# Performance work log

Hardware: AMD Instinct MI355X
Metric: run time of the kernel (lower is better)

Reference implementation:

```python
"""Two-layer hybrid decoder trunk: parallel causal multi-scale pooling mixer + multi-head latent attention,
merged by per-channel sigmoid gates (Griffin-style), followed by a dense SwiGLU FFN. 16 learned meta tokens
are prepended before layer 0 and dropped from the output.

Inputs:  x (BATCH, SEQ, D_MODEL) float32 plus learned parameters (per-layer tensors stacked on a leading DEPTH axis).
Output:  (BATCH, SEQ, D_MODEL).
"""
import jax, jax.numpy as jnp
from jax import lax

D_MODEL = 1024
BATCH = 16
SEQ = 2048
DEPTH = 2

N_META = 16
POOL_WINDOWS = (2, 4, 8, 16)
POOL_GROUP = 128
POOL_WIDTH = POOL_GROUP * len(POOL_WINDOWS)
N_HEADS = 16
QK_NOPE = 64
QK_ROPE = 32
V_DIM = 64
Q_RANK = 256
KV_RANK = 128
QK_DIM = QK_NOPE + QK_ROPE
ATT_WIDTH = N_HEADS * V_DIM
SM_SCALE = QK_DIM ** -0.5
ROPE_THETA = 10000.0
Q_BLOCK = 128
D_FF = -(-8 * D_MODEL // (3 * 256)) * 256
NORM_EPS = 1e-6
MASK_VALUE = -1e30
D_IN = POOL_WIDTH + Q_RANK + KV_RANK + QK_ROPE + 2 * D_MODEL
IN_OFFSETS = (POOL_WIDTH,
              POOL_WIDTH + Q_RANK,
              POOL_WIDTH + Q_RANK + KV_RANK,
              POOL_WIDTH + Q_RANK + KV_RANK + QK_ROPE,
              POOL_WIDTH + Q_RANK + KV_RANK + QK_ROPE + D_MODEL)


def rmsnorm(x, g):
    xf = x.astype(jnp.float32)
    y = xf * lax.rsqrt(jnp.mean(xf * xf, axis=-1, keepdims=True) + NORM_EPS)
    return (y * g.astype(jnp.float32)).astype(x.dtype)


def rope_tables(length):
    inv = 1.0 / (ROPE_THETA ** (jnp.arange(0, QK_ROPE, 2, dtype=jnp.float32) / QK_ROPE))
    ang = jnp.arange(length, dtype=jnp.float32)[:, None] * inv[None, :]
    return jnp.cos(ang), jnp.sin(ang)


def apply_rope(x, cos, sin):
    xf = x.astype(jnp.float32)
    x1, x2 = jnp.split(xf, 2, axis=-1)
    out = jnp.concatenate([x1 * cos - x2 * sin, x1 * sin + x2 * cos], axis=-1)
    return out.astype(x.dtype)


def pool_mixer(u, pool_w, pool_scale):
    B, L, _ = u.shape
    cs = jnp.cumsum(u.astype(jnp.float32), axis=1)
    cs0 = jnp.concatenate([jnp.zeros((B, 1, POOL_WIDTH), jnp.float32), cs], axis=1)
    t = jnp.arange(L, dtype=jnp.float32)[:, None]
    groups = []
    for g, w in enumerate(POOL_WINDOWS):
        c = cs0[:, :, g * POOL_GROUP:(g + 1) * POOL_GROUP]
        prev = jnp.pad(c[:, :L + 1 - w], ((0, 0), (w, 0), (0, 0)))
        wsum = (c - prev)[:, 1:]
        count = jnp.minimum(t + 1.0, float(w))
        ug = u[:, :, g * POOL_GROUP:(g + 1) * POOL_GROUP].astype(jnp.float32)
        groups.append(wsum / count - ug)
    y = jnp.stack(groups, axis=2).astype(u.dtype)
    y = jnp.einsum('blgc,gcd->blgd', y, pool_w).reshape(B, L, POOL_WIDTH)
    return y * pool_scale


def mla_attention(q_nope, q_rope, k_nope, k_rope, v):
    L = q_nope.shape[1]
    outs = []
    for start in range(0, L, Q_BLOCK):
        end = min(start + Q_BLOCK, L)
        s = (jnp.einsum('bqhd,bkhd->bhqk', q_nope[:, start:end], k_nope[:, :end])
             + jnp.einsum('bqhr,bkr->bhqk', q_rope[:, start:end], k_rope[:, :end]))
        s = s.astype(jnp.float32) * SM_SCALE
        mask = jnp.arange(end)[None, :] <= jnp.arange(start, end)[:, None]
        s = jnp.where(mask[None, None], s, MASK_VALUE)
        p = jax.nn.softmax(s, axis=-1).astype(v.dtype)
        outs.append(jnp.einsum('bhqk,bkhd->bqhd', p, v[:, :end]))
    return jnp.concatenate(outs, axis=1)


def hybrid_layer(h, cos, sin, g_mix, w_in, pool_w, pool_scale, q_norm_g, kv_norm_g, w_uq, w_ukv,
                 w_pa, w_pb, w_o, g_ffn, w_gate, w_up, w_down):
    B, L, _ = h.shape
    hn = rmsnorm(h, g_mix)
    z = hn @ w_in
    u, c_q, c_kv, k_rope, gate_a, gate_b = jnp.split(z, IN_OFFSETS, axis=-1)
    a = pool_mixer(u, pool_w, pool_scale)
    q = (rmsnorm(c_q, q_norm_g) @ w_uq).reshape(B, L, N_HEADS, QK_DIM)
    q_nope, q_rope = q[..., :QK_NOPE], q[..., QK_NOPE:]
    q_rope = apply_rope(q_rope, cos[:, None, :], sin[:, None, :])
    kv = (rmsnorm(c_kv, kv_norm_g) @ w_ukv).reshape(B, L, N_HEADS, QK_NOPE + V_DIM)
    k_nope, v = kv[..., :QK_NOPE], kv[..., QK_NOPE:]
    k_rope = apply_rope(k_rope, cos, sin)
    b = mla_attention(q_nope, q_rope, k_nope, k_rope, v).reshape(B, L, ATT_WIDTH)
    merged = jax.nn.sigmoid(gate_a) * (a @ w_pa) + jax.nn.sigmoid(gate_b) * (b @ w_pb)
    h = h + merged @ w_o
    hn = rmsnorm(h, g_ffn)
    h = h + (jax.nn.silu(hn @ w_gate) * (hn @ w_up)) @ w_down
    return h


def setup_inputs(seed: int = 0) -> dict:
    key = jax.random.key(seed)
    ks = jax.random.split(key, 20)

    def w(k, shape, fan_in):
        return jax.random.normal(k, shape, jnp.float32) * (fan_in ** -0.5)

    def gain(k, shape):
        return 1.0 + 0.05 * jax.random.normal(k, shape, jnp.float32)

    return {
        "x": jax.random.normal(ks[0], (BATCH, SEQ, D_MODEL), jnp.float32),
        "meta_tokens": jax.random.normal(ks[1], (N_META, D_MODEL), jnp.float32),
        "norm_mix_g": gain(ks[2], (DEPTH, D_MODEL)),
        "w_in": w(ks[3], (DEPTH, D_MODEL, D_IN), D_MODEL),
        "pool_w": w(ks[4], (DEPTH, len(POOL_WINDOWS), POOL_GROUP, POOL_GROUP), POOL_GROUP),
        "pool_scale": gain(ks[5], (DEPTH, POOL_WIDTH)),
        "q_norm_g": gain(ks[6], (DEPTH, Q_RANK)),
        "kv_norm_g": gain(ks[7], (DEPTH, KV_RANK)),
        "w_uq": w(ks[8], (DEPTH, Q_RANK, N_HEADS * QK_DIM), Q_RANK),
        "w_ukv": w(ks[9], (DEPTH, KV_RANK, N_HEADS * (QK_NOPE + V_DIM)), KV_RANK),
        "w_pa": w(ks[10], (DEPTH, POOL_WIDTH, D_MODEL), POOL_WIDTH),
        "w_pb": w(ks[11], (DEPTH, ATT_WIDTH, D_MODEL), ATT_WIDTH),
        "w_o": w(ks[12], (DEPTH, D_MODEL, D_MODEL), D_MODEL),
        "norm_ffn_g": gain(ks[13], (DEPTH, D_MODEL)),
        "w_gate": w(ks[14], (DEPTH, D_MODEL, D_FF), D_MODEL),
        "w_up": w(ks[15], (DEPTH, D_MODEL, D_FF), D_MODEL),
        "w_down": w(ks[16], (DEPTH, D_FF, D_MODEL), D_FF),
        "final_norm_g": gain(ks[17], (D_MODEL,)),
    }


def reference(x, meta_tokens, norm_mix_g, w_in, pool_w, pool_scale, q_norm_g, kv_norm_g, w_uq, w_ukv,
              w_pa, w_pb, w_o, norm_ffn_g, w_gate, w_up, w_down, final_norm_g):
    B = x.shape[0]
    meta = jnp.broadcast_to(meta_tokens.astype(x.dtype)[None], (B, N_META, D_MODEL))
    h = jnp.concatenate([meta, x], axis=1)
    cos, sin = rope_tables(h.shape[1])
    for i in range(DEPTH):
        h = hybrid_layer(h, cos, sin, norm_mix_g[i], w_in[i], pool_w[i], pool_scale[i], q_norm_g[i],
                         kv_norm_g[i], w_uq[i], w_ukv[i], w_pa[i], w_pb[i], w_o[i], norm_ffn_g[i],
                         w_gate[i], w_up[i], w_down[i])
    return rmsnorm(h, final_norm_g)[:, N_META:]
```

## Files before the change

### kernel.hip

```cpp
#include <hip/hip_runtime.h>
#include <hip/hip_cooperative_groups.h>
#include <cstdio>
#include <cstdint>
#include <cmath>
namespace cg = cooperative_groups;
namespace pg8 {
#define PG8_LAS __attribute__((address_space(3)))
typedef unsigned short bf16_t;
typedef short bf16x8 __attribute__((ext_vector_type(8)));
typedef float f32x4 __attribute__((ext_vector_type(4)));
typedef unsigned u32x4 __attribute__((ext_vector_type(4)));
constexpr int BM = 256, BK = 64, HALF = 128, HTB = HALF * BK * 2  , STAGE_BYTES = 8 * HTB, NXCD = 8, WGM = 8;

__host__ __device__ __forceinline__ int lds_byte(int r, int c) { const int st = (r >> 4) * 2 + (c >> 5), rr = r & 15, cc = c & 31, ob = rr * 64 + cc * 2; return st * 1024 + (ob ^ (((ob >> 9) & 1) << 5)); }
__host__ __device__ __forceinline__ void stage_rc(int b, int& R, int& C) { const int st = b / 1024, sb = b % 1024, swz = sb ^ (((sb >> 9) & 1) << 5); R = (st >> 1) * 16 + swz / 64; C = (st & 1) * 32 + (swz % 64) / 2; }
__host__ __device__ __forceinline__ int perm32(int rho) { const int n = rho >> 4, i = rho & 15; return 8 * (i >> 2) + 4 * n + (i & 3); }

struct Unit { int pm, pn; };
struct Gemm { const bf16_t* A; const bf16_t* Bt; int M, N, K; };

struct StaticOrder {
    int nM, nN, nwg, G, c;
    __host__ __device__ void init(int M, int N, int G_, int c_) { nM = M / BM; nN = N / BM; nwg = nM * nN; G = G_; c = c_; }
    __host__ __device__ bool next(int i, Unit& u) const {
        const long L = (long)i * G + c; if (L >= nwg) return false;
        int wgid = (int)L; { const int q = nwg / NXCD, r = nwg % NXCD, xcd = wgid % NXCD, off = wgid / NXCD; wgid = (xcd < r ? xcd * (q + 1) : r * (q + 1) + (xcd - r) * q) + off; }
        const int nig = WGM * nN, gid = wgid / nig, fm = gid * WGM, gsz = (nM - fm) < WGM ? (nM - fm) : WGM;
        u.pm = fm + ((wgid % nig) % gsz); u.pn = (wgid % nig) / gsz; return true;
    }
    __device__ __forceinline__ void a_ready(const Unit&) const {}
    __device__ __forceinline__ void done(const Unit&) const {}
};

template <class Epi, class Sched, bool ALIGN_EPI = false, bool SP2 = false>
__device__ __forceinline__ void gemm_phase(PG8_LAS unsigned char* lds, const Gemm g, const Sched& S, const Epi& E) {
    int tid_ = threadIdx.x; asm volatile("" : "+v"(tid_));
    const int tid = tid_, wid = __builtin_amdgcn_readfirstlane(tid >> 6), lane = tid & 63, wr = wid >> 2, wc = wid & 3, fr = lane & 15, fq = lane >> 4;
    int K_ = g.K; asm volatile("" : "+s"(K_));
    const int K = K_, nt = K / BK;
    unsigned voffA[2], voffB[2];
#pragma unroll
    for (int i = 0; i < 2; ++i) { int R, C; stage_rc(tid * 16 + i * 8192, R, C); const int Rb = Epi::PERM ? ((R & ~31) + perm32(R & 31)) : R;
        voffA[i] = (unsigned)(R * K + C) * 2u; voffB[i] = (unsigned)(Rb * K + C) * 2u; }
    const size_t kstep = (size_t)(BK * 2);
    const size_t hstep = (size_t)HALF * K * 2;
    const size_t tstep = 2 * hstep;
    const unsigned ldsw = (unsigned)wid * 1024u;
    const int aoff = lds_byte(wr * 64 + fr, fq * 8), boff = lds_byte(wc * 32 + fr, fq * 8);
#define PG8_SA(b, h) (((b) * 2 + (h)) * HTB)
#define PG8_SB(b, h) ((4 + (b) * 2 + (h)) * HTB)
#define PG8_STAGE(bufoff, gbase, voff) do { _Pragma("unroll") for (int _i = 0; _i < 2; ++_i) \
        __builtin_amdgcn_global_load_lds((const unsigned*)((const char*)(gbase) + (voff)[_i]), (PG8_LAS unsigned*)(lds + (bufoff) + ldsw + _i * 8192), 16, 0, 0); } while (0)
#define PG8_LDA(dst, b, h) do { _Pragma("unroll") for (int m = 0; m < 4; ++m) _Pragma("unroll") for (int k = 0; k < 2; ++k) dst[m][k] = *(const PG8_LAS bf16x8*)(lds + PG8_SA(b, h) + aoff + m * 2048 + k * 1024); } while (0)
#define PG8_LDB(dst, b, h) do { _Pragma("unroll") for (int n = 0; n < 2; ++n) _Pragma("unroll") for (int k = 0; k < 2; ++k) dst[n][k] = *(const PG8_LAS bf16x8*)(lds + PG8_SB(b, h) + boff + n * 2048 + k * 1024); } while (0)
#define PG8_MMA(ai, bj, At, Bt) do { __builtin_amdgcn_s_setprio(1); _Pragma("unroll") for (int m = 0; m < 4; ++m) _Pragma("unroll") for (int n = 0; n < 2; ++n) _Pragma("unroll") for (int k = 0; k < 2; ++k) \
        acc[ai][bj][m][n] = __builtin_amdgcn_mfma_f32_16x16x32_bf16(Bt[n][k], At[m][k], acc[ai][bj][m][n], 0, 0, 0); __builtin_amdgcn_s_setprio(0); } while (0)
#define PG8_WAIT_V(n) asm volatile("s_waitcnt vmcnt(" #n ")" ::: "memory")
#define PG8_WAIT_L(n) asm volatile("s_waitcnt lgkmcnt(" #n ")" ::: "memory")
#define PG8_BAR __builtin_amdgcn_s_barrier()
#define PG8_SCHED __builtin_amdgcn_sched_barrier(0)
    Unit cur, nxt; int ui = 0;
    if (!S.next(0, cur)) return;
    f32x4 acc[2][2][4][2];
#pragma unroll
    for (int a = 0; a < 2; ++a)
#pragma unroll
        for (int b = 0; b < 2; ++b)
#pragma unroll
            for (int m = 0; m < 4; ++m)
#pragma unroll
                for (int n = 0; n < 2; ++n) acc[a][b][m][n] = (f32x4){0.f, 0.f, 0.f, 0.f};
    bf16x8 At[4][2], B0[2][2], B1[2][2];
    const char* cA = (const char*)g.A + (size_t)cur.pm * tstep; const char* cB = (const char*)g.Bt + (size_t)cur.pn * tstep;
    S.a_ready(cur);
    if constexpr (SP2) {
        PG8_STAGE(PG8_SB(0, 0), cB, voffB); PG8_STAGE(PG8_SB(0, 1), cB + hstep, voffB); PG8_STAGE(PG8_SA(0, 0), cA, voffA); PG8_STAGE(PG8_SA(0, 1), cA + hstep, voffA);
        if (wr == 1) PG8_BAR;
        PG8_WAIT_V(2); PG8_BAR;
        PG8_STAGE(PG8_SB(1, 0), cB + kstep, voffB); PG8_STAGE(PG8_SA(1, 0), cA + kstep, voffA); PG8_STAGE(PG8_SB(1, 1), cB + hstep + kstep, voffB);
        PG8_WAIT_V(6); PG8_BAR;
    } else {
        PG8_STAGE(PG8_SB(0, 0), cB, voffB); PG8_STAGE(PG8_SA(0, 0), cA, voffA); PG8_STAGE(PG8_SB(0, 1), cB + hstep, voffB); PG8_STAGE(PG8_SA(0, 1), cA + hstep, voffA);
        if (wr == 1) PG8_BAR;
        PG8_WAIT_V(4); PG8_BAR;
        PG8_STAGE(PG8_SB(1, 0), cB + kstep, voffB); PG8_STAGE(PG8_SA(1, 0), cA + kstep, voffA); PG8_STAGE(PG8_SB(1, 1), cB + hstep + kstep, voffB);
        PG8_WAIT_V(6); PG8_BAR;
    }
    for (;;) {
        const bool has_next = S.next(ui + 1, nxt);
        const char* nA = has_next ? (const char*)g.A + (size_t)nxt.pm * tstep : cA; const char* nB = has_next ? (const char*)g.Bt + (size_t)nxt.pn * tstep : cB;
        for (int t = 0; t < nt; t += 2) {
            const bool last = (t == nt - 2);
            const char* a1 = cA + (size_t)(t + 1) * kstep;
            const char* a2 = last ? nA : cA + (size_t)(t + 2) * kstep; const char* b2 = last ? nB : cB + (size_t)(t + 2) * kstep;
            const char* a3 = a2 + kstep; const char* b3 = b2 + kstep;
            if (last && has_next) S.a_ready(nxt);
            if constexpr (SP2) {
            PG8_LDB(B0, 0, 0); PG8_LDB(B1, 0, 1); PG8_SCHED; PG8_LDA(At, 0, 0); PG8_STAGE(PG8_SA(1, 1), a1 + hstep, voffA);
            PG8_WAIT_V(8); PG8_WAIT_L(0); PG8_BAR; PG8_MMA(0, 0, At, B0); PG8_MMA(0, 1, At, B1); PG8_BAR; PG8_SCHED;
            PG8_LDA(At, 0, 1); PG8_STAGE(PG8_SB(0, 0), b2, voffB); PG8_STAGE(PG8_SB(0, 1), b2 + hstep, voffB); PG8_STAGE(PG8_SA(0, 0), a2, voffA);
            PG8_WAIT_V(8); PG8_WAIT_L(0); PG8_BAR; PG8_MMA(1, 0, At, B0); PG8_MMA(1, 1, At, B1); PG8_BAR; PG8_SCHED;
            PG8_LDB(B0, 1, 0); PG8_LDB(B1, 1, 1); PG8_SCHED; PG8_LDA(At, 1, 0); PG8_STAGE(PG8_SA(0, 1), a2 + hstep, voffA);
            PG8_WAIT_V(8); PG8_WAIT_L(0); PG8_BAR; PG8_MMA(0, 0, At, B0); PG8_MMA(0, 1, At, B1); PG8_BAR; PG8_SCHED;
            PG8_LDA(At, 1, 1); PG8_STAGE(PG8_SB(1, 0), b3, voffB); PG8_STAGE(PG8_SB(1, 1), b3 + hstep, voffB); PG8_STAGE(PG8_SA(1, 0), a3, voffA);
            PG8_WAIT_V(8); PG8_WAIT_L(0); PG8_BAR; PG8_MMA(1, 0, At, B0); PG8_MMA(1, 1, At, B1); PG8_BAR; PG8_SCHED;
            } else {
            PG8_LDB(B0, 0, 0); PG8_SCHED; PG8_LDA(At, 0, 0); PG8_STAGE(PG8_SA(1, 1), a1 + hstep, voffA);
            PG8_WAIT_L(8); PG8_BAR; PG8_WAIT_L(0); PG8_MMA(0, 0, At, B0); PG8_BAR; PG8_SCHED;
            PG8_LDB(B1, 0, 1); PG8_STAGE(PG8_SB(0, 0), b2, voffB);
            PG8_BAR; PG8_WAIT_L(0); PG8_MMA(0, 1, At, B1); PG8_BAR;
            PG8_LDA(At, 0, 1); PG8_STAGE(PG8_SA(0, 0), a2, voffA);
            PG8_BAR; PG8_WAIT_L(0); PG8_MMA(1, 0, At, B0); PG8_BAR; PG8_SCHED;
            PG8_STAGE(PG8_SB(0, 1), b2 + hstep, voffB);
            PG8_WAIT_V(6); PG8_BAR; PG8_MMA(1, 1, At, B1); PG8_BAR;
            PG8_LDB(B0, 1, 0); PG8_SCHED; PG8_LDA(At, 1, 0); PG8_STAGE(PG8_SA(0, 1), a2 + hstep, voffA);
            PG8_WAIT_L(8); PG8_BAR; PG8_WAIT_L(0); PG8_MMA(0, 0, At, B0); PG8_BAR; PG8_SCHED;
            PG8_LDB(B1, 1, 1); PG8_STAGE(PG8_SB(1, 0), b3, voffB);
            PG8_BAR; PG8_WAIT_L(0); PG8_MMA(0, 1, At, B1); PG8_BAR;
            PG8_LDA(At, 1, 1); PG8_STAGE(PG8_SA(1, 0), a3, voffA);
            PG8_BAR; PG8_WAIT_L(0); PG8_MMA(1, 0, At, B0); PG8_BAR; PG8_SCHED;
            PG8_STAGE(PG8_SB(1, 1), b3 + hstep, voffB);
            PG8_WAIT_V(6); PG8_BAR; PG8_MMA(1, 1, At, B1); PG8_BAR;
            }
        }
        if constexpr (ALIGN_EPI) { if (wr == 0) PG8_BAR; }
        if constexpr (!Epi::AFTER_DRAIN) { E(acc, cur, wr, wc, fr, fq); S.done(cur); }
        if (!has_next) break;
#pragma unroll
        for (int a = 0; a < 2; ++a)
#pragma unroll
            for (int b = 0; b < 2; ++b)
#pragma unroll
                for (int m = 0; m < 4; ++m)
#pragma unroll
                    for (int n = 0; n < 2; ++n) acc[a][b][m][n] = (f32x4){0.f, 0.f, 0.f, 0.f};
        cur = nxt; cA = nA; cB = nB; ++ui;
        if constexpr (ALIGN_EPI) { if (wr == 1) PG8_BAR; }
    }
    PG8_WAIT_V(0);
    if constexpr (!ALIGN_EPI) { if (wr == 0) PG8_BAR; }
    PG8_BAR;
    if constexpr (Epi::AFTER_DRAIN) { E.fused(acc, cur, wr, wc, fr, fq, lds, wid, lane); S.done(cur); }
#undef PG8_SA
#undef PG8_SB
#undef PG8_STAGE
#undef PG8_LDA
#undef PG8_LDB
#undef PG8_MMA
#undef PG8_WAIT_V
#undef PG8_WAIT_L
#undef PG8_BAR
#undef PG8_SCHED
}
}
#define LAS __attribute__((address_space(3)))
typedef unsigned short bf16;
typedef float f32x4 __attribute__((ext_vector_type(4)));
typedef float f32x16 __attribute__((ext_vector_type(16)));
typedef short bf16x8 __attribute__((ext_vector_type(8)));
typedef short s16x4 __attribute__((ext_vector_type(4)));
typedef unsigned u32x2 __attribute__((ext_vector_type(2)));
typedef unsigned u32x4 __attribute__((ext_vector_type(4)));

#ifndef MK_COOP
#define MK_COOP 1
#endif

constexpr int NB = 16, SEQ = 2048, NMETA = 16, L = SEQ + NMETA, D = 1024, M = NB * L;
constexpr int DFF = 2816, NH = 16, NZ = 3072;
constexpr float EPS = 1e-6f;
constexpr float QSCALE = 0.10206207261596577f * 1.4426950408889634f;
constexpr int NPHASE = 18;

constexpr size_t MiB = (size_t)1 << 20;
constexpr size_t WS_COS = 0, WS_SIN = 256 * 1024, WS_SS = 1 * MiB, WS_HM = 4 * MiB, WS_KR = 5 * MiB, WS_W = 8 * MiB, W_LAYER = 32 * MiB;
constexpr size_t W_IN = 0, W_UQ = 6 * MiB, W_UKV = 7 * MiB, W_C = 8 * MiB, W_PB = 9 * MiB, W_O = 11 * MiB, W_GU = 13 * MiB, W_D = 24 * MiB;
constexpr size_t WS_HB = 72 * MiB, WS_Y = WS_HB, WS_CQ = WS_HB + 33 * MiB, WS_CKV = WS_HB + 50 * MiB, WS_AO = WS_HB;
constexpr size_t WS_ZG = 137 * MiB, WS_BIG = 266 * MiB, WS_Q = WS_BIG, WS_KV = WS_BIG + 97 * MiB, WS_Z1 = WS_BIG, WS_MG = WS_BIG, WS_ACT = WS_BIG;
constexpr size_t WS_END = 492 * MiB;
static_assert(WS_SS + (size_t)M * 16 * 4 <= WS_HM && WS_KR + (size_t)M * 32 * 2 <= WS_W && WS_W + 2 * W_LAYER <= WS_HB, "ws map 1");
static_assert(WS_HB + (size_t)M * 1024 * 2 <= WS_ZG && WS_ZG + (size_t)M * 2048 * 2 <= WS_BIG && WS_Q + (size_t)M * 1536 * 2 <= WS_KV && WS_KV + (size_t)M * 2048 * 2 <= WS_END, "ws map 2");
static_assert(WS_ACT + (size_t)M * DFF * 2 <= WS_END && WS_CKV + (size_t)M * 128 * 2 <= WS_ZG && WS_CQ + (size_t)M * 256 * 2 <= WS_CKV && WS_Y + (size_t)M * 512 * 2 <= WS_CQ, "ws map 3");
static_assert(W_D + (size_t)1024 * DFF * 2 <= W_LAYER, "ws map 4");

struct Params {
    const float* in[18];
    float* out; unsigned char* ws;
    int ph_lo, ph_hi;
};

__device__ __forceinline__ const float* INP(const Params& p, int i) { asm volatile("" : "+s"(i)); return p.in[i]; }
__device__ __forceinline__ unsigned pk2(float lo, float hi) {
    typedef float f2_t __attribute__((ext_vector_type(2))); typedef __bf16 b2_t __attribute__((ext_vector_type(2)));
    f2_t v = {lo, hi}; b2_t b = __builtin_convertvector(v, b2_t); return __builtin_bit_cast(unsigned, b);
}
__device__ __forceinline__ float bflo(unsigned w) { return __uint_as_float(w << 16); }
__device__ __forceinline__ float bfhi(unsigned w) { return __uint_as_float(w & 0xffff0000u); }
__device__ __forceinline__ float bf1(bf16 x) { return __uint_as_float((unsigned)x << 16); }
__device__ __forceinline__ float wave_sum(float v) {
#pragma unroll
    for (int o = 1; o < 64; o <<= 1) v += __shfl_xor(v, o);
    return v;
}
__device__ __forceinline__ float sigmoidf_(float x) { return __builtin_amdgcn_rcpf(1.0f + __builtin_amdgcn_exp2f(-1.4426950408889634f * x)); }
__device__ __forceinline__ float row_rstd(const float* ss, int row) {
    const f32x4* p = (const f32x4*)(ss + (size_t)row * 16); const f32x4 a = p[0], b = p[1], c = p[2], d = p[3];
    const float s = ((a.x + a.y) + (a.z + a.w)) + ((b.x + b.y) + (b.z + b.w)) + ((c.x + c.y) + (c.z + c.w)) + ((d.x + d.y) + (d.z + d.w));
    return rsqrtf(s * (1.0f / 1024.0f) + EPS);
}

namespace pg8 {
#define EPI_ROW(ai, m) (u.pm * 256 + (ai) * 128 + wr * 64 + (m) * 16 + fr)
#define EPI_COL(bj, n) (u.pn * 256 + (bj) * 128 + wc * 32 + (n) * 16 + 4 * fq)
#define EPI_LOOP_ROWS _Pragma("unroll") for (int ai = 0; ai < 2; ++ai) _Pragma("unroll") for (int m = 0; m < 4; ++m)
#define EPI_LOOP_COLS _Pragma("unroll") for (int bj = 0; bj < 2; ++bj) _Pragma("unroll") for (int n = 0; n < 2; ++n)
typedef unsigned u32x2e __attribute__((ext_vector_type(2)));

struct EpiZ {
    static constexpr bool PERM = false, AFTER_DRAIN = false;
    const float* ss; bf16_t* z1; bf16_t* zg;
    __device__ __forceinline__ void operator()(const f32x4 (&acc)[2][2][4][2], const Unit& u, int wr, int wc, int fr, int fq) const {
        const bool gate = u.pn >= 4;
        EPI_LOOP_ROWS { const int row = EPI_ROW(ai, m); const float rs = row_rstd(ss, row);
            EPI_LOOP_COLS { const int col = EPI_COL(bj, n); f32x4 v = acc[ai][bj][m][n] * rs; u32x2e w;
                if (gate) { w.x = pk2(sigmoidf_(v[0]), sigmoidf_(v[1])); w.y = pk2(sigmoidf_(v[2]), sigmoidf_(v[3])); *(u32x2e*)(zg + (size_t)row * 2048 + (col - 1024)) = w; }
                else { w.x = pk2(v[0], v[1]); w.y = pk2(v[2], v[3]); *(u32x2e*)(z1 + (size_t)row * 1024 + col) = w; } } }
    }
};
struct EpiBf {
    static constexpr bool PERM = false, AFTER_DRAIN = false;
    bf16_t* o; int ldc;
    __device__ __forceinline__ void operator()(const f32x4 (&acc)[2][2][4][2], const Unit& u, int wr, int wc, int fr, int fq) const {
        EPI_LOOP_ROWS { const int row = EPI_ROW(ai, m);
            EPI_LOOP_COLS { const int col = EPI_COL(bj, n); const f32x4 v = acc[ai][bj][m][n]; u32x2e w; w.x = pk2(v[0], v[1]); w.y = pk2(v[2], v[3]); *(u32x2e*)(o + (size_t)row * ldc + col) = w; } }
    }
};
struct EpiQ {
    static constexpr bool PERM = false, AFTER_DRAIN = false;
    bf16_t* q; const float* cs; const float* sn;
    __device__ __forceinline__ void operator()(const f32x4 (&acc)[2][2][4][2], const Unit& u, int wr, int wc, int fr, int fq) const {
        const bool rope = u.pn >= 4;
        EPI_LOOP_ROWS { const int row = EPI_ROW(ai, m); const int t = row % L;
            f32x4 c4 = {1.f, 1.f, 1.f, 1.f}, s4 = {0.f, 0.f, 0.f, 0.f};
            if (rope) { c4 = *(const f32x4*)(cs + t * 16 + 4 * fq); s4 = *(const f32x4*)(sn + t * 16 + 4 * fq); }
#pragma unroll
            for (int bj = 0; bj < 2; ++bj) { const f32x4 x1 = acc[ai][bj][m][0], x2 = acc[ai][bj][m][1]; f32x4 o1, o2;
                if (rope) { o1 = x1 * c4 - x2 * s4; o2 = x1 * s4 + x2 * c4; } else { o1 = x1; o2 = x2; }
                o1 = o1 * QSCALE; o2 = o2 * QSCALE; u32x2e w1, w2; w1.x = pk2(o1[0], o1[1]); w1.y = pk2(o1[2], o1[3]); w2.x = pk2(o2[0], o2[1]); w2.y = pk2(o2[2], o2[3]);
                *(u32x2e*)(q + (size_t)row * 1536 + EPI_COL(bj, 0)) = w1; *(u32x2e*)(q + (size_t)row * 1536 + EPI_COL(bj, 1)) = w2; } }
    }
};
struct EpiTA {
    static constexpr bool PERM = false, AFTER_DRAIN = false;
    bf16_t* zg;
    __device__ __forceinline__ void operator()(const f32x4 (&acc)[2][2][4][2], const Unit& u, int wr, int wc, int fr, int fq) const {
        EPI_LOOP_ROWS { const int row = EPI_ROW(ai, m);
            EPI_LOOP_COLS { const int col = EPI_COL(bj, n); u32x2e* p = (u32x2e*)(zg + (size_t)row * 2048 + col); const u32x2e g = *p; const f32x4 v = acc[ai][bj][m][n];
                u32x2e w; w.x = pk2(bflo(g.x) * v[0], bfhi(g.x) * v[1]); w.y = pk2(bflo(g.y) * v[2], bfhi(g.y) * v[3]); *p = w; } }
    }
};
struct EpiMG {
    static constexpr bool PERM = false, AFTER_DRAIN = false;
    const bf16_t* zg; bf16_t* mg;
    __device__ __forceinline__ void operator()(const f32x4 (&acc)[2][2][4][2], const Unit& u, int wr, int wc, int fr, int fq) const {
        EPI_LOOP_ROWS { const int row = EPI_ROW(ai, m);
            EPI_LOOP_COLS { const int col = EPI_COL(bj, n); const u32x2e ta = *(const u32x2e*)(zg + (size_t)row * 2048 + col), gb = *(const u32x2e*)(zg + (size_t)row * 2048 + 1024 + col);
                const f32x4 v = acc[ai][bj][m][n]; u32x2e w;
                w.x = pk2(bflo(ta.x) + bflo(gb.x) * v[0], bfhi(ta.x) + bfhi(gb.x) * v[1]); w.y = pk2(bflo(ta.y) + bflo(gb.y) * v[2], bfhi(ta.y) + bfhi(gb.y) * v[3]);
                *(u32x2e*)(mg + (size_t)row * 1024 + col) = w; } }
    }
};
struct EpiRes {
    static constexpr bool PERM = false, AFTER_DRAIN = false;
    const float* x; const float* meta; bool first;
    float* out; float* hm; bf16_t* hb; float* ss;
    __device__ __forceinline__ void operator()(const f32x4 (&acc)[2][2][4][2], const Unit& u, int wr, int wc, int fr, int fq) const {
        EPI_LOOP_ROWS { const int row = EPI_ROW(ai, m); const int b = row / L, t = row - b * L;
            float* po = t < NMETA ? hm + (size_t)(b * NMETA + t) * D : out + ((size_t)b * SEQ + (t - NMETA)) * D;
            const float* pi = first ? (t < NMETA ? meta + (size_t)t * D : x + ((size_t)b * SEQ + (t - NMETA)) * D) : po;
            float s = 0.f;
            EPI_LOOP_COLS { const int col = EPI_COL(bj, n); const f32x4 v = *(const f32x4*)(pi + col) + acc[ai][bj][m][n];
                *(f32x4*)(po + col) = v; u32x2e w; w.x = pk2(v[0], v[1]); w.y = pk2(v[2], v[3]); *(u32x2e*)(hb + (size_t)row * 1024 + col) = w;
                s += (v[0] * v[0] + v[1] * v[1]) + (v[2] * v[2] + v[3] * v[3]); }
            s += __shfl_xor(s, 16); s += __shfl_xor(s, 32);
            if (fq == 0) ss[(size_t)row * 16 + u.pn * 4 + wc] = s; }
    }
};
struct EpiSw {
    static constexpr bool PERM = false, AFTER_DRAIN = false;
    const float* ss; bf16_t* act;
    __device__ __forceinline__ void operator()(const f32x4 (&acc)[2][2][4][2], const Unit& u, int wr, int wc, int fr, int fq) const {
        EPI_LOOP_ROWS { const int row = EPI_ROW(ai, m); const float rs = row_rstd(ss, row);
#pragma unroll
            for (int bj = 0; bj < 2; ++bj) { const f32x4 g = acc[ai][bj][m][0] * rs, up = acc[ai][bj][m][1] * rs; f32x4 a;
#pragma unroll
                for (int j = 0; j < 4; ++j) a[j] = g[j] * sigmoidf_(g[j]) * up[j];
                const int oc = (u.pn * 256 + bj * 128 + wc * 32) / 2 + 4 * fq; u32x2e w; w.x = pk2(a[0], a[1]); w.y = pk2(a[2], a[3]);
                *(u32x2e*)(act + (size_t)row * DFF + oc) = w; } }
    }
};
}
__device__ __forceinline__ void tr_item(const float* sp, int ldsrc, const float* kscale, int k0, bf16* dst_n0, int K, LAS float* scr, int lane) {
#pragma unroll 8
    for (int i = 0; i < 32; ++i) { const int kk = 2 * i + (lane >> 5); float v = sp ? sp[(size_t)(k0 + kk) * ldsrc] : 0.f; if (kscale) v *= kscale[k0 + kk]; scr[kk * 33 + (lane & 31)] = v; }
    asm volatile("s_waitcnt lgkmcnt(0)" ::: "memory");
    const int c = lane & 7;
#pragma unroll
    for (int j = 0; j < 4; ++j) { const int n = (lane >> 3) + 8 * j; const LAS float* s = scr + (8 * c) * 33 + n;
        u32x4 o; o.x = pk2(s[0 * 33], s[1 * 33]); o.y = pk2(s[2 * 33], s[3 * 33]); o.z = pk2(s[4 * 33], s[5 * 33]); o.w = pk2(s[6 * 33], s[7 * 33]);
        *(u32x4*)(dst_n0 + (size_t)n * K + k0 + 8 * c) = o; }
    asm volatile("s_waitcnt lgkmcnt(0)" ::: "memory");
}

constexpr int I_IN = 16 * 96, I_UQ = 4 * 48, I_UKV = 2 * 64, I_PB = 16 * 32, I_O = 16 * 32, I_GU = 16 * 176, I_D = 44 * 32;
constexpr int I_LAYER = I_IN + I_UQ + I_UKV + I_PB + I_O + I_GU + I_D;

__device__ __forceinline__ void prologue(const Params& p, LAS unsigned char* lds) {
    int tid_ = threadIdx.x; asm volatile("" : "+v"(tid_));
    const int lane = tid_ & 63, wave = __builtin_amdgcn_readfirstlane(tid_ >> 6), gw = blockIdx.x * 8 + wave, NGW = gridDim.x * 8; (void)wave;
    unsigned char* ws = p.ws;
    LAS float* scr = (LAS float*)(lds + wave * 16384);
    const int nl = lane & 31;
    for (int it = gw; it < 2 * I_LAYER; it += NGW) {
        const int l = it / I_LAYER; int r = it - l * I_LAYER;
        unsigned char* wl = ws + WS_W + (size_t)l * W_LAYER;
        if (r < I_IN) { const int nblk = 96, kb = r / nblk, nb = r % nblk, n = nb * 32 + nl;
            const float* src = INP(p, 3) + (size_t)l * 1024 * 2976; const float* sp = n < 928 ? src + n : (n < 1024 ? nullptr : src + (n - 96));
            tr_item(sp, 2976, INP(p, 2) + l * 1024, kb * 64, (bf16*)(wl + W_IN) + (size_t)nb * 32 * 1024, 1024, scr, lane); continue; } r -= I_IN;
        if (r < I_UQ) { const int nblk = 48, kb = r / nblk, nb = r % nblk, n = nb * 32 + nl;
            const float* src = INP(p, 8) + (size_t)l * 256 * 1536; const int sc = n < 1024 ? (n >> 6) * 96 + (n & 63) : ((n - 1024) >> 5) * 96 + 64 + (n & 31);
            tr_item(src + sc, 1536, nullptr, kb * 64, (bf16*)(wl + W_UQ) + (size_t)nb * 32 * 256, 256, scr, lane); continue; } r -= I_UQ;
        if (r < I_UKV) { const int nblk = 64, kb = r / nblk, nb = r % nblk, n = nb * 32 + nl;
            const float* src = INP(p, 9) + (size_t)l * 128 * 2048;
            tr_item(src + n, 2048, nullptr, kb * 64, (bf16*)(wl + W_UKV) + (size_t)nb * 32 * 128, 128, scr, lane); continue; } r -= I_UKV;
        if (r < I_PB) { const int nblk = 32, kb = r / nblk, nb = r % nblk, n = nb * 32 + nl;
            const float* src = INP(p, 11) + (size_t)l * 1024 * 1024;
            tr_item(src + n, 1024, nullptr, kb * 64, (bf16*)(wl + W_PB) + (size_t)nb * 32 * 1024, 1024, scr, lane); continue; } r -= I_PB;
        if (r < I_O) { const int nblk = 32, kb = r / nblk, nb = r % nblk, n = nb * 32 + nl;
            const float* src = INP(p, 12) + (size_t)l * 1024 * 1024;
            tr_item(src + n, 1024, nullptr, kb * 64, (bf16*)(wl + W_O) + (size_t)nb * 32 * 1024, 1024, scr, lane); continue; } r -= I_O;
        if (r < I_GU) { const int nblk = 176, kb = r / nblk, nb = r % nblk;
            const float* src = (nl < 16 ? INP(p, 14) : INP(p, 15)) + (size_t)l * 1024 * DFF + nb * 16 + (nl & 15);
            tr_item(src, DFF, INP(p, 13) + l * 1024, kb * 64, (bf16*)(wl + W_GU) + (size_t)nb * 32 * 1024, 1024, scr, lane); continue; } r -= I_GU;
        { const int nblk = 32, kb = r / nblk, nb = r % nblk, n = nb * 32 + nl;
            const float* src = INP(p, 16) + (size_t)l * DFF * 1024;
            tr_item(src + n, 1024, nullptr, kb * 64, (bf16*)(wl + W_D) + (size_t)nb * 32 * DFF, DFF, scr, lane); }
    }
    { const int gt = gw * 64 + lane, NT = NGW * 64;
      for (int idx = gt; idx < 2 * 65536; idx += NT) {
          const int l = idx >> 16, r = idx & 65535, n = r & 1023, kc = r >> 10, g = kc >> 4, i0 = (kc & 15) * 8;
          const float* pw = INP(p, 4) + (size_t)l * 4 * 128 * 128 + (size_t)g * 128 * 128 + (size_t)i0 * 128;
          const float* psc = INP(p, 5) + l * 512 + g * 128;
          const float* wpa = INP(p, 10) + (size_t)l * 512 * 1024 + (size_t)g * 128 * 1024 + n;
          float a[8] = {0.f, 0.f, 0.f, 0.f, 0.f, 0.f, 0.f, 0.f};
          for (int j = 0; j < 128; ++j) { const float w = psc[j] * wpa[(size_t)j * 1024];
#pragma unroll
              for (int e = 0; e < 8; ++e) a[e] += pw[e * 128 + j] * w; }
          u32x4 o; o.x = pk2(a[0], a[1]); o.y = pk2(a[2], a[3]); o.z = pk2(a[4], a[5]); o.w = pk2(a[6], a[7]);
          *(u32x4*)((bf16*)(ws + WS_W + (size_t)l * W_LAYER + W_C) + (size_t)n * 512 + kc * 8) = o; }
      float* cs = (float*)(ws + WS_COS); float* sn = (float*)(ws + WS_SIN);
      for (int idx = gt; idx < L * 16; idx += NT) { const int t = idx >> 4, i = idx & 15;
          const float inv = 1.0f / powf(10000.0f, (float)(2 * i) / 32.0f); const float ang = (float)t * inv;
          const double a = (double)ang; const double k = rint(a * 0.15915494309189535); const double rr = a - k * 6.283185307179586;
          const double r2 = rr * rr;
          double sv = rr * (1.0 + r2 * (-1.0/6 + r2 * (1.0/120 + r2 * (-1.0/5040 + r2 * (1.0/362880 + r2 * (-1.0/39916800 + r2 * (1.0/6227020800.0 + r2 * (-1.0/1307674368000.0 + r2 * (1.0/355687428096000.0)))))))));
          double cv = 1.0 + r2 * (-0.5 + r2 * (1.0/24 + r2 * (-1.0/720 + r2 * (1.0/40320 + r2 * (-1.0/3628800 + r2 * (1.0/479001600.0 + r2 * (-1.0/87178291200.0 + r2 * (1.0/20922789888000.0 + r2 * (-1.0/6402373705728000.0)))))))));
          cs[idx] = (float)cv; sn[idx] = (float)sv; }
    }
    { bf16* hb = (bf16*)(ws + WS_HB); float* ss = (float*)(ws + WS_SS);
      for (int m = gw; m < M; m += NGW) { const int b = m / L, t = m - b * L;
          const float* src = t < NMETA ? INP(p, 1) + (size_t)t * D : INP(p, 0) + ((size_t)b * SEQ + (t - NMETA)) * D;
          float s = 0.f;
#pragma unroll
          for (int j = 0; j < 4; ++j) { const f32x4 v = *(const f32x4*)(src + 256 * j + 4 * lane); s += (v[0] * v[0] + v[1] * v[1]) + (v[2] * v[2] + v[3] * v[3]);
              u32x2 w; w.x = pk2(v[0], v[1]); w.y = pk2(v[2], v[3]); *(u32x2*)(hb + (size_t)m * 1024 + 256 * j + 4 * lane) = w; }
          s = wave_sum(s);
          if (lane < 16) ss[(size_t)m * 16 + lane] = lane == 0 ? s : 0.f; }
    }
}

__device__ __forceinline__ void phase_elem(const Params& p, int l) {
    int tid_ = threadIdx.x; asm volatile("" : "+v"(tid_));
    const int lane = tid_ & 63, wave = __builtin_amdgcn_readfirstlane(tid_ >> 6), gw = blockIdx.x * 8 + wave, NGW = gridDim.x * 8; (void)wave;
    unsigned char* ws = p.ws;
    const bf16* Z1 = (const bf16*)(ws + WS_Z1); bf16* Y = (bf16*)(ws + WS_Y); bf16* CQ = (bf16*)(ws + WS_CQ); bf16* CKV = (bf16*)(ws + WS_CKV); bf16* KR = (bf16*)(ws + WS_KR);
    const float* cs = (const float*)(ws + WS_COS); const float* sn = (const float*)(ws + WS_SIN);
    const float* qg = INP(p, 6) + l * 256; const float* kg = INP(p, 7) + l * 128;
    const f32x4 qg4 = *(const f32x4*)(qg + 4 * lane); const float kg0 = kg[2 * lane], kg1 = kg[2 * lane + 1];
    const int grp = lane >> 4, win = 2 << grp;
    for (int m = gw; m < M; m += NGW) { const int b = m / L, t = m - b * L; const bf16* z = Z1 + (size_t)m * 1024;
        { const u32x2 v = *(const u32x2*)(z + 512 + 4 * lane); const float a0 = bflo(v.x), a1 = bfhi(v.x), a2 = bflo(v.y), a3 = bfhi(v.y);
          const float s = wave_sum((a0 * a0 + a1 * a1) + (a2 * a2 + a3 * a3)); const float rs = rsqrtf(s * (1.0f / 256.0f) + EPS);
          u32x2 w; w.x = pk2(a0 * rs * qg4[0], a1 * rs * qg4[1]); w.y = pk2(a2 * rs * qg4[2], a3 * rs * qg4[3]); *(u32x2*)(CQ + (size_t)m * 256 + 4 * lane) = w; }
        { const unsigned v = *(const unsigned*)(z + 768 + 2 * lane); const float a0 = bflo(v), a1 = bfhi(v);
          const float s = wave_sum(a0 * a0 + a1 * a1); const float rs = rsqrtf(s * (1.0f / 128.0f) + EPS);
          *(unsigned*)(CKV + (size_t)m * 128 + 2 * lane) = pk2(a0 * rs * kg0, a1 * rs * kg1); }
        if (lane < 16) { const float x1 = bf1(z[896 + lane]), x2 = bf1(z[912 + lane]); const float c = cs[t * 16 + lane], s = sn[t * 16 + lane];
          KR[(size_t)m * 32 + lane] = (bf16)(pk2(x1 * c - x2 * s, 0.f) & 0xffffu); KR[(size_t)m * 32 + 16 + lane] = (bf16)(pk2(x1 * s + x2 * c, 0.f) & 0xffffu); }
        { const int cnt = (t + 1) < win ? (t + 1) : win; float sum[8], cur[8];
          { const u32x4 v = *(const u32x4*)(z + 8 * lane); cur[0] = bflo(v.x); cur[1] = bfhi(v.x); cur[2] = bflo(v.y); cur[3] = bfhi(v.y); cur[4] = bflo(v.z); cur[5] = bfhi(v.z); cur[6] = bflo(v.w); cur[7] = bfhi(v.w); }
#pragma unroll
          for (int e = 0; e < 8; ++e) sum[e] = cur[e];
          for (int j = 1; j < cnt; ++j) { const u32x4 v = *(const u32x4*)(z - (size_t)j * 1024 + 8 * lane);
              sum[0] += bflo(v.x); sum[1] += bfhi(v.x); sum[2] += bflo(v.y); sum[3] += bfhi(v.y); sum[4] += bflo(v.z); sum[5] += bfhi(v.z); sum[6] += bflo(v.w); sum[7] += bfhi(v.w); }
          const float ic = 1.0f / (float)cnt; u32x4 o;
          o.x = pk2(sum[0] * ic - cur[0], sum[1] * ic - cur[1]); o.y = pk2(sum[2] * ic - cur[2], sum[3] * ic - cur[3]);
          o.z = pk2(sum[4] * ic - cur[4], sum[5] * ic - cur[5]); o.w = pk2(sum[6] * ic - cur[6], sum[7] * ic - cur[7]);
          *(u32x4*)(Y + (size_t)m * 512 + 8 * lane) = o; }
    }
}

__device__ __forceinline__ void phase_final(const Params& p) {
    int tid_ = threadIdx.x; asm volatile("" : "+v"(tid_));
    const int lane = tid_ & 63, wave = __builtin_amdgcn_readfirstlane(tid_ >> 6), gw = blockIdx.x * 8 + wave, NGW = gridDim.x * 8; (void)wave;
    const float* ss = (const float*)(p.ws + WS_SS); const float* g = INP(p, 17);
    for (int r = gw; r < NB * SEQ; r += NGW) { const int b = r / SEQ, t = r - b * SEQ; const int m = b * L + NMETA + t;
        const float rs = row_rstd(ss, m); float* o = p.out + (size_t)r * D;
#pragma unroll
        for (int j = 0; j < 4; ++j) { const f32x4 v = *(const f32x4*)(o + 256 * j + 4 * lane), gg = *(const f32x4*)(g + 256 * j + 4 * lane); *(f32x4*)(o + 256 * j + 4 * lane) = v * rs * gg; } }
}

namespace att {
constexpr int KROW = 208, KBUF = 64 * KROW, VBUF = 8192, OFF_K = 0, OFF_V = 2 * KBUF, LDS_BYTES = 2 * KBUF + 2 * VBUF;
__device__ __forceinline__ int crow(int r, int hi) { return (r & 3) + 8 * (r >> 2) + 4 * hi; }
#define ATT_MFMA(a, b, c) __builtin_amdgcn_mfma_f32_32x32x16_bf16((a), (b), (c), 0, 0, 0)
typedef short v4i16_t __attribute__((ext_vector_type(4)));
__device__ __forceinline__ s16x4 vtr(const LAS unsigned char* p) { return __builtin_bit_cast(s16x4, __builtin_amdgcn_ds_read_tr16_b64_v4i16((LAS v4i16_t*)p)); }

__device__ __forceinline__ void attn_unit(LAS unsigned char* lds, const bf16* Q, const bf16* KV, const bf16* KR, bf16* AO, int b, int h, int qi) {
    int tid_ = threadIdx.x; asm volatile("" : "+v"(tid_));
    const int tid = tid_, lane = tid & 63, wid = tid >> 6, r32 = lane & 31, hi = lane >> 5;
    const int row0 = NMETA + 256 * (qi - 1), nt = 4 * qi + 1;
    const int qrow = row0 + 32 * wid + r32, qrc = qrow < 0 ? 0 : qrow;
    const size_t rb = (size_t)b * L;
    bf16x8 qf[6];
    { const bf16* qp = Q + (rb + qrc) * 1536;
#pragma unroll
      for (int d0 = 0; d0 < 4; ++d0) qf[d0] = *(const bf16x8*)(qp + h * 64 + 16 * d0 + 8 * hi);
#pragma unroll
      for (int d0 = 4; d0 < 6; ++d0) qf[d0] = *(const bf16x8*)(qp + 1024 + h * 32 + 16 * (d0 - 4) + 8 * hi); }
    const int lk = tid >> 3, lc = tid & 7, rk = (tid >> 2) & 63, rc = tid & 3;
    u32x4 pk_ = {0, 0, 0, 0}, pv_ = {0, 0, 0, 0}, pr_ = {0, 0, 0, 0};
#define ATT_GLOAD(kt) do { int kg = 64 * (kt) + lk; kg = kg > L - 1 ? L - 1 : kg; const bf16* kp = KV + (rb + kg) * 2048 + h * 128 + lc * 8; pk_ = *(const u32x4*)kp; pv_ = *(const u32x4*)(kp + 64); \
        if (tid < 256) { int kg2 = 64 * (kt) + rk; kg2 = kg2 > L - 1 ? L - 1 : kg2; pr_ = *(const u32x4*)(KR + (rb + kg2) * 32 + rc * 8); } } while (0)
#define ATT_LSTORE(bufi) do { *(LAS u32x4*)(lds + OFF_K + (bufi) * KBUF + lk * KROW + lc * 16) = pk_; *(LAS u32x4*)(lds + OFF_V + (bufi) * VBUF + (lc >> 2) * 4096 + lk * 64 + (lc & 3) * 16) = pv_; \
        if (tid < 256) *(LAS u32x4*)(lds + OFF_K + (bufi) * KBUF + rk * KROW + 128 + rc * 16) = pr_; } while (0)
    float mrun = -INFINITY, lrun = 0.f; f32x16 o0, o1;
#pragma unroll
    for (int i = 0; i < 16; ++i) { o0[i] = 0.f; o1[i] = 0.f; }
    ATT_GLOAD(0); ATT_LSTORE(0); __syncthreads();
    for (int kt = 0; kt < nt; ++kt) {
        const int buf = kt & 1;
        if (kt + 1 < nt) ATT_GLOAD(kt + 1);
        f32x16 p0, p1;
#pragma unroll
        for (int i = 0; i < 16; ++i) { p0[i] = 0.f; p1[i] = 0.f; }
        const LAS unsigned char* kb = lds + OFF_K + buf * KBUF + r32 * KROW + hi * 16;
#pragma unroll
        for (int d0 = 0; d0 < 6; ++d0) { const bf16x8 a0 = *(const LAS bf16x8*)(kb + d0 * 32), a1 = *(const LAS bf16x8*)(kb + 32 * KROW + d0 * 32);
            p0 = ATT_MFMA(a0, qf[d0], p0); p1 = ATT_MFMA(a1, qf[d0], p1); }
        if (64 * kt + 63 > row0 + 32 * wid) {
#pragma unroll
            for (int i = 0; i < 16; ++i) { const int key = 64 * kt + crow(i, hi); if (key > qrc) p0[i] = -INFINITY; if (key + 32 > qrc) p1[i] = -INFINITY; }
        }
        float mx = fmaxf(p0[0], p1[0]);
#pragma unroll
        for (int i = 1; i < 16; ++i) mx = fmaxf(mx, fmaxf(p0[i], p1[i]));
        mx = fmaxf(mx, __shfl_xor(mx, 32));
        const float mnew = fmaxf(mrun, mx), alpha = __builtin_amdgcn_exp2f(mrun - mnew);
        float ls = 0.f;
#pragma unroll
        for (int i = 0; i < 16; ++i) { p0[i] = __builtin_amdgcn_exp2f(p0[i] - mnew); p1[i] = __builtin_amdgcn_exp2f(p1[i] - mnew); ls += p0[i] + p1[i]; }
        lrun = lrun * alpha + ls; mrun = mnew;
#pragma unroll
        for (int i = 0; i < 16; ++i) { o0[i] *= alpha; o1[i] *= alpha; }
        bf16x8 pa[4];
#pragma unroll
        for (int s = 0; s < 2; ++s) { u32x4 w;
            w.x = pk2(p0[8 * s + 0], p0[8 * s + 1]); w.y = pk2(p0[8 * s + 2], p0[8 * s + 3]); w.z = pk2(p0[8 * s + 4], p0[8 * s + 5]); w.w = pk2(p0[8 * s + 6], p0[8 * s + 7]); pa[s] = __builtin_bit_cast(bf16x8, w);
            w.x = pk2(p1[8 * s + 0], p1[8 * s + 1]); w.y = pk2(p1[8 * s + 2], p1[8 * s + 3]); w.z = pk2(p1[8 * s + 4], p1[8 * s + 5]); w.w = pk2(p1[8 * s + 6], p1[8 * s + 7]); pa[2 + s] = __builtin_bit_cast(bf16x8, w); }
        const LAS unsigned char* vb = lds + OFF_V + buf * VBUF + (4 * hi + ((lane & 15) >> 2)) * 64 + ((lane >> 4) & 1) * 32 + (lane & 3) * 8;
#pragma unroll
        for (int ks = 0; ks < 4; ++ks) {
            const s16x4 l0 = vtr(vb + ks * 1024), h0 = vtr(vb + ks * 1024 + 512), l1 = vtr(vb + 4096 + ks * 1024), h1 = vtr(vb + 4096 + ks * 1024 + 512);
            const bf16x8 v0 = {l0[0], l0[1], l0[2], l0[3], h0[0], h0[1], h0[2], h0[3]}, v1 = {l1[0], l1[1], l1[2], l1[3], h1[0], h1[1], h1[2], h1[3]};
            o0 = ATT_MFMA(v0, pa[ks], o0); o1 = ATT_MFMA(v1, pa[ks], o1); }
        if (kt + 1 < nt) ATT_LSTORE(buf ^ 1);
        __syncthreads();
    }
    const float lt = lrun + __shfl_xor(lrun, 32), inv = 1.0f / lt;
    if (qrow >= 0) { bf16* op = AO + (rb + qrow) * 1024 + h * 64;
#pragma unroll
        for (int g = 0; g < 4; ++g) { u32x2 w0, w1;
            w0.x = pk2(o0[4 * g] * inv, o0[4 * g + 1] * inv); w0.y = pk2(o0[4 * g + 2] * inv, o0[4 * g + 3] * inv);
            w1.x = pk2(o1[4 * g] * inv, o1[4 * g + 1] * inv); w1.y = pk2(o1[4 * g + 2] * inv, o1[4 * g + 3] * inv);
            *(u32x2*)(op + 8 * g + 4 * hi) = w0; *(u32x2*)(op + 32 + 8 * g + 4 * hi) = w1; } }
#undef ATT_GLOAD
#undef ATT_LSTORE
}
}

constexpr int LDS_BYTES = 131072 + 1024;
__global__ void __launch_bounds__(512, 2) mk_fwd(Params p) {
    extern __shared__ __attribute__((aligned(16))) unsigned char lds_raw[];
    LAS unsigned char* lds = (LAS unsigned char*)lds_raw;
    const int G = gridDim.x;
    unsigned char* ws = p.ws;
    const int lo = p.ph_lo, hi = p.ph_hi;
#define IN(k) (lo <= (k) && (k) < hi)
#define SEAM(k) do { if (IN(k) && IN((k) + 1)) { cg::this_grid().sync(); } } while (0)
    bf16* HB = (bf16*)(ws + WS_HB); float* SS = (float*)(ws + WS_SS); bf16* ZG = (bf16*)(ws + WS_ZG);

    if (IN(0)) { prologue(p, lds); }
    SEAM(0);
    for (int l = 0; l < 2; ++l) {
        const int pb = 1 + 8 * l;
        unsigned char* wl = ws + WS_W + (size_t)l * W_LAYER;
        if (IN(pb + 0)) {
            pg8::Gemm g{HB, (const bf16*)(wl + W_IN), M, NZ, 1024}; pg8::StaticOrder S; S.init(M, NZ, G, (int)blockIdx.x);
            pg8::EpiZ E{SS, (bf16*)(ws + WS_Z1), ZG};
            pg8::gemm_phase<pg8::EpiZ, pg8::StaticOrder, true, true>(lds, g, S, E);
        }
        SEAM(pb + 0);
        if (IN(pb + 1)) { phase_elem(p, l); }
        SEAM(pb + 1);
        if (IN(pb + 2)) {
            { pg8::Gemm g{(const bf16*)(ws + WS_CQ), (const bf16*)(wl + W_UQ), M, 1536, 256}; pg8::StaticOrder S; S.init(M, 1536, G, (int)blockIdx.x);
              pg8::EpiQ E{(bf16*)(ws + WS_Q), (const float*)(ws + WS_COS), (const float*)(ws + WS_SIN)};
              pg8::gemm_phase<pg8::EpiQ, pg8::StaticOrder, true, true>(lds, g, S, E); }
            { pg8::Gemm g{(const bf16*)(ws + WS_CKV), (const bf16*)(wl + W_UKV), M, 2048, 128}; pg8::StaticOrder S; S.init(M, 2048, G, (int)blockIdx.x);
              pg8::EpiBf E{(bf16*)(ws + WS_KV), 2048};
              pg8::gemm_phase<pg8::EpiBf, pg8::StaticOrder, true, true>(lds, g, S, E); }
            { pg8::Gemm g{(const bf16*)(ws + WS_Y), (const bf16*)(wl + W_C), M, 1024, 512}; pg8::StaticOrder S; S.init(M, 1024, G, (int)blockIdx.x);
              pg8::EpiTA E{ZG};
              pg8::gemm_phase<pg8::EpiTA, pg8::StaticOrder, true, true>(lds, g, S, E); }
        }
        SEAM(pb + 2);
        if (IN(pb + 3)) {
            for (int bh = blockIdx.x; bh < NB * NH; bh += G)
                for (int qi = 8; qi >= 0; --qi)
                    att::attn_unit(lds, (const bf16*)(ws + WS_Q), (const bf16*)(ws + WS_KV), (const bf16*)(ws + WS_KR), (bf16*)(ws + WS_AO), bh / NH, bh % NH, qi);
        }
        SEAM(pb + 3);
        if (IN(pb + 4)) {
            pg8::Gemm g{(const bf16*)(ws + WS_AO), (const bf16*)(wl + W_PB), M, 1024, 1024}; pg8::StaticOrder S; S.init(M, 1024, G, (int)blockIdx.x);
            pg8::EpiMG E{ZG, (bf16*)(ws + WS_MG)};
            pg8::gemm_phase<pg8::EpiMG, pg8::StaticOrder, true, true>(lds, g, S, E);
        }
        SEAM(pb + 4);
        if (IN(pb + 5)) {
            pg8::Gemm g{(const bf16*)(ws + WS_MG), (const bf16*)(wl + W_O), M, 1024, 1024}; pg8::StaticOrder S; S.init(M, 1024, G, (int)blockIdx.x);
            pg8::EpiRes E{INP(p, 0), INP(p, 1), l == 0, p.out, (float*)(ws + WS_HM), HB, SS};
            pg8::gemm_phase<pg8::EpiRes, pg8::StaticOrder, true, true>(lds, g, S, E);
        }
        SEAM(pb + 5);
        if (IN(pb + 6)) {
            pg8::Gemm g{HB, (const bf16*)(wl + W_GU), M, 2 * DFF, 1024}; pg8::StaticOrder S; S.init(M, 2 * DFF, G, (int)blockIdx.x);
            pg8::EpiSw E{SS, (bf16*)(ws + WS_ACT)};
            pg8::gemm_phase<pg8::EpiSw, pg8::StaticOrder, true, true>(lds, g, S, E);
        }
        SEAM(pb + 6);
        if (IN(pb + 7)) {
            pg8::Gemm g{(const bf16*)(ws + WS_ACT), (const bf16*)(wl + W_D), M, 1024, DFF}; pg8::StaticOrder S; S.init(M, 1024, G, (int)blockIdx.x);
            pg8::EpiRes E{INP(p, 0), INP(p, 1), false, p.out, (float*)(ws + WS_HM), HB, SS};
            pg8::gemm_phase<pg8::EpiRes, pg8::StaticOrder, true, true>(lds, g, S, E);
        }
        SEAM(pb + 7);
    }
    if (IN(17)) { phase_final(p); }
#undef IN
#undef SEAM
}

extern "C" void kernel_launch(void* const* d_in, const int* in_sizes, int n_in, void* d_out, int out_size, void* d_ws, size_t ws_size, hipStream_t stream) {
    static int grid = 0;
    if (grid == 0) {
        if (n_in != 18 || out_size != NB * SEQ * D || ws_size < WS_END) { fprintf(stderr, "kernel_launch: unexpected shapes (n_in %d out %d ws %zu need %zu)\n", n_in, out_size, ws_size, (size_t)WS_END); grid = -1; return; }
        int dev = 0, cus = 0, per_cu = 0;
        hipGetDevice(&dev); hipDeviceGetAttribute(&cus, hipDeviceAttributeMultiprocessorCount, dev);
        if (hipFuncSetAttribute((const void*)mk_fwd, hipFuncAttributeMaxDynamicSharedMemorySize, LDS_BYTES) != hipSuccess) { fprintf(stderr, "kernel_launch: hipFuncSetAttribute failed\n"); grid = -1; return; }
        if (hipOccupancyMaxActiveBlocksPerMultiprocessor(&per_cu, (const void*)mk_fwd, 512, LDS_BYTES) != hipSuccess || per_cu < 1) { fprintf(stderr, "kernel_launch: occupancy query says %d\n", per_cu); per_cu = 1; }
        (void)hipGetLastError();
        grid = cus;
    }
    if (grid < 0) return;
    Params p{};
    for (int i = 0; i < 18; ++i) p.in[i] = (const float*)d_in[i];
    p.out = (float*)d_out; p.ws = (unsigned char*)d_ws;
#if MK_COOP
    p.ph_lo = 0; p.ph_hi = NPHASE;
    void* args[] = {&p};
    hipError_t e = hipLaunchCooperativeKernel((const void*)mk_fwd, dim3(grid), dim3(512), args, LDS_BYTES, stream);
    if (e != hipSuccess) fprintf(stderr, "kernel_launch: cooperative launch failed: %s (grid %d)\n", hipGetErrorString(e), grid);
#else
    for (int k = 0; k < NPHASE; ++k) { p.ph_lo = k; p.ph_hi = k + 1; hipLaunchKernelGGL(mk_fwd, dim3(grid), dim3(512), LDS_BYTES, stream, p); }
#endif
}
```

Baseline: 4.354 ms.

## Widen GEMM epilogue stores via column permutation and keep residual in bf16

All epilogues switch to a permuted column layout (PERM=true), so each lane writes 8 contiguous bf16 values in one 16-byte store instead of two 8-byte stores. The weight-transpose and KR rope-layout code are changed to match that permutation. The fp32 residual stream, previously kept in the output buffer and a meta buffer, is dropped; the residual is now read back from the bf16 hidden buffer, and the final norm reads bf16 and writes fp32 output. Intermediates Y/CQ/CKV/AO move into the output buffer as scratch, and the pooling loop is unrolled; this cuts memory traffic but lowers residual precision to bf16, and a DUP_MASK debug hook is added.

```diff
diff --git a/kernel.hip b/kernel.hip
--- a/kernel.hip
+++ b/kernel.hip
@@ -175,12 +175,13 @@
 constexpr size_t MiB = (size_t)1 << 20;
 constexpr size_t WS_COS = 0, WS_SIN = 256 * 1024, WS_SS = 1 * MiB, WS_HM = 4 * MiB, WS_KR = 5 * MiB, WS_W = 8 * MiB, W_LAYER = 32 * MiB;
 constexpr size_t W_IN = 0, W_UQ = 6 * MiB, W_UKV = 7 * MiB, W_C = 8 * MiB, W_PB = 9 * MiB, W_O = 11 * MiB, W_GU = 13 * MiB, W_D = 24 * MiB;
-constexpr size_t WS_HB = 72 * MiB, WS_Y = WS_HB, WS_CQ = WS_HB + 33 * MiB, WS_CKV = WS_HB + 50 * MiB, WS_AO = WS_HB;
+constexpr size_t WS_HB = 72 * MiB;
+constexpr size_t OUT_Y = 0, OUT_CQ = 33 * MiB, OUT_CKV = 50 * MiB, OUT_AO = 0;
 constexpr size_t WS_ZG = 137 * MiB, WS_BIG = 266 * MiB, WS_Q = WS_BIG, WS_KV = WS_BIG + 97 * MiB, WS_Z1 = WS_BIG, WS_MG = WS_BIG, WS_ACT = WS_BIG;
 constexpr size_t WS_END = 492 * MiB;
 static_assert(WS_SS + (size_t)M * 16 * 4 <= WS_HM && WS_KR + (size_t)M * 32 * 2 <= WS_W && WS_W + 2 * W_LAYER <= WS_HB, "ws map 1");
 static_assert(WS_HB + (size_t)M * 1024 * 2 <= WS_ZG && WS_ZG + (size_t)M * 2048 * 2 <= WS_BIG && WS_Q + (size_t)M * 1536 * 2 <= WS_KV && WS_KV + (size_t)M * 2048 * 2 <= WS_END, "ws map 2");
-static_assert(WS_ACT + (size_t)M * DFF * 2 <= WS_END && WS_CKV + (size_t)M * 128 * 2 <= WS_ZG && WS_CQ + (size_t)M * 256 * 2 <= WS_CKV && WS_Y + (size_t)M * 512 * 2 <= WS_CQ, "ws map 3");
+static_assert(WS_ACT + (size_t)M * DFF * 2 <= WS_END && OUT_CKV + (size_t)M * 128 * 2 <= (size_t)128 * MiB && OUT_CQ + (size_t)M * 256 * 2 <= OUT_CKV && OUT_Y + (size_t)M * 512 * 2 <= OUT_CQ && OUT_AO + (size_t)M * 1024 * 2 <= (size_t)128 * MiB, "ws map 3");
 static_assert(W_D + (size_t)1024 * DFF * 2 <= W_LAYER, "ws map 4");
 
 struct Params {
@@ -211,92 +212,89 @@
 
 namespace pg8 {
 #define EPI_ROW(ai, m) (u.pm * 256 + (ai) * 128 + wr * 64 + (m) * 16 + fr)
-#define EPI_COL(bj, n) (u.pn * 256 + (bj) * 128 + wc * 32 + (n) * 16 + 4 * fq)
+#define EPI_COL8(bj) (u.pn * 256 + (bj) * 128 + wc * 32 + 8 * fq)
 #define EPI_LOOP_ROWS _Pragma("unroll") for (int ai = 0; ai < 2; ++ai) _Pragma("unroll") for (int m = 0; m < 4; ++m)
-#define EPI_LOOP_COLS _Pragma("unroll") for (int bj = 0; bj < 2; ++bj) _Pragma("unroll") for (int n = 0; n < 2; ++n)
+#define EPI_LOOP_BJ _Pragma("unroll") for (int bj = 0; bj < 2; ++bj)
 typedef unsigned u32x2e __attribute__((ext_vector_type(2)));
+__device__ __forceinline__ u32x4 pack8(const f32x4 a, const f32x4 b) { u32x4 w; w.x = pk2(a[0], a[1]); w.y = pk2(a[2], a[3]); w.z = pk2(b[0], b[1]); w.w = pk2(b[2], b[3]); return w; }
+__device__ __forceinline__ f32x4 unlo(const u32x4 w) { return (f32x4){bflo(w.x), bfhi(w.x), bflo(w.y), bfhi(w.y)}; }
+__device__ __forceinline__ f32x4 unhi(const u32x4 w) { return (f32x4){bflo(w.z), bfhi(w.z), bflo(w.w), bfhi(w.w)}; }
+__device__ __forceinline__ f32x4 sig4(const f32x4 v) { return (f32x4){sigmoidf_(v[0]), sigmoidf_(v[1]), sigmoidf_(v[2]), sigmoidf_(v[3])}; }
 
 struct EpiZ {
-    static constexpr bool PERM = false, AFTER_DRAIN = false;
+    static constexpr bool PERM = true, AFTER_DRAIN = false;
     const float* ss; bf16_t* z1; bf16_t* zg;
     __device__ __forceinline__ void operator()(const f32x4 (&acc)[2][2][4][2], const Unit& u, int wr, int wc, int fr, int fq) const {
         const bool gate = u.pn >= 4;
         EPI_LOOP_ROWS { const int row = EPI_ROW(ai, m); const float rs = row_rstd(ss, row);
-            EPI_LOOP_COLS { const int col = EPI_COL(bj, n); f32x4 v = acc[ai][bj][m][n] * rs; u32x2e w;
-                if (gate) { w.x = pk2(sigmoidf_(v[0]), sigmoidf_(v[1])); w.y = pk2(sigmoidf_(v[2]), sigmoidf_(v[3])); *(u32x2e*)(zg + (size_t)row * 2048 + (col - 1024)) = w; }
-                else { w.x = pk2(v[0], v[1]); w.y = pk2(v[2], v[3]); *(u32x2e*)(z1 + (size_t)row * 1024 + col) = w; } } }
+            EPI_LOOP_BJ { const int col = EPI_COL8(bj); f32x4 v0 = acc[ai][bj][m][0] * rs, v1 = acc[ai][bj][m][1] * rs;
+                if (gate) { *(u32x4*)(zg + (size_t)row * 2048 + (col - 1024)) = pack8(sig4(v0), sig4(v1)); }
+                else { *(u32x4*)(z1 + (size_t)row * 1024 + col) = pack8(v0, v1); } } }
     }
 };
 struct EpiBf {
-    static constexpr bool PERM = false, AFTER_DRAIN = false;
+    static constexpr bool PERM = true, AFTER_DRAIN = false;
     bf16_t* o; int ldc;
     __device__ __forceinline__ void operator()(const f32x4 (&acc)[2][2][4][2], const Unit& u, int wr, int wc, int fr, int fq) const {
         EPI_LOOP_ROWS { const int row = EPI_ROW(ai, m);
-            EPI_LOOP_COLS { const int col = EPI_COL(bj, n); const f32x4 v = acc[ai][bj][m][n]; u32x2e w; w.x = pk2(v[0], v[1]); w.y = pk2(v[2], v[3]); *(u32x2e*)(o + (size_t)row * ldc + col) = w; } }
+            EPI_LOOP_BJ { *(u32x4*)(o + (size_t)row * ldc + EPI_COL8(bj)) = pack8(acc[ai][bj][m][0], acc[ai][bj][m][1]); } }
     }
 };
 struct EpiQ {
-    static constexpr bool PERM = false, AFTER_DRAIN = false;
+    static constexpr bool PERM = true, AFTER_DRAIN = false;
     bf16_t* q; const float* cs; const float* sn;
     __device__ __forceinline__ void operator()(const f32x4 (&acc)[2][2][4][2], const Unit& u, int wr, int wc, int fr, int fq) const {
         const bool rope = u.pn >= 4;
         EPI_LOOP_ROWS { const int row = EPI_ROW(ai, m); const int t = row % L;
             f32x4 c4 = {1.f, 1.f, 1.f, 1.f}, s4 = {0.f, 0.f, 0.f, 0.f};
             if (rope) { c4 = *(const f32x4*)(cs + t * 16 + 4 * fq); s4 = *(const f32x4*)(sn + t * 16 + 4 * fq); }
-#pragma unroll
-            for (int bj = 0; bj < 2; ++bj) { const f32x4 x1 = acc[ai][bj][m][0], x2 = acc[ai][bj][m][1]; f32x4 o1, o2;
+            EPI_LOOP_BJ { const f32x4 x1 = acc[ai][bj][m][0], x2 = acc[ai][bj][m][1]; f32x4 o1, o2;
                 if (rope) { o1 = x1 * c4 - x2 * s4; o2 = x1 * s4 + x2 * c4; } else { o1 = x1; o2 = x2; }
-                o1 = o1 * QSCALE; o2 = o2 * QSCALE; u32x2e w1, w2; w1.x = pk2(o1[0], o1[1]); w1.y = pk2(o1[2], o1[3]); w2.x = pk2(o2[0], o2[1]); w2.y = pk2(o2[2], o2[3]);
-                *(u32x2e*)(q + (size_t)row * 1536 + EPI_COL(bj, 0)) = w1; *(u32x2e*)(q + (size_t)row * 1536 + EPI_COL(bj, 1)) = w2; } }
+                *(u32x4*)(q + (size_t)row * 1536 + EPI_COL8(bj)) = pack8(o1 * QSCALE, o2 * QSCALE); } }
     }
 };
 struct EpiTA {
-    static constexpr bool PERM = false, AFTER_DRAIN = false;
+    static constexpr bool PERM = true, AFTER_DRAIN = false;
     bf16_t* zg;
     __device__ __forceinline__ void operator()(const f32x4 (&acc)[2][2][4][2], const Unit& u, int wr, int wc, int fr, int fq) const {
         EPI_LOOP_ROWS { const int row = EPI_ROW(ai, m);
-            EPI_LOOP_COLS { const int col = EPI_COL(bj, n); u32x2e* p = (u32x2e*)(zg + (size_t)row * 2048 + col); const u32x2e g = *p; const f32x4 v = acc[ai][bj][m][n];
-                u32x2e w; w.x = pk2(bflo(g.x) * v[0], bfhi(g.x) * v[1]); w.y = pk2(bflo(g.y) * v[2], bfhi(g.y) * v[3]); *p = w; } }
+            EPI_LOOP_BJ { u32x4* p = (u32x4*)(zg + (size_t)row * 2048 + EPI_COL8(bj)); const u32x4 g = *p;
+                *p = pack8(unlo(g) * acc[ai][bj][m][0], unhi(g) * acc[ai][bj][m][1]); } }
     }
 };
 struct EpiMG {
-    static constexpr bool PERM = false, AFTER_DRAIN = false;
+    static constexpr bool PERM = true, AFTER_DRAIN = false;
     const bf16_t* zg; bf16_t* mg;
     __device__ __forceinline__ void operator()(const f32x4 (&acc)[2][2][4][2], const Unit& u, int wr, int wc, int fr, int fq) const {
         EPI_LOOP_ROWS { const int row = EPI_ROW(ai, m);
-            EPI_LOOP_COLS { const int col = EPI_COL(bj, n); const u32x2e ta = *(const u32x2e*)(zg + (size_t)row * 2048 + col), gb = *(const u32x2e*)(zg + (size_t)row * 2048 + 1024 + col);
-                const f32x4 v = acc[ai][bj][m][n]; u32x2e w;
-                w.x = pk2(bflo(ta.x) + bflo(gb.x) * v[0], bfhi(ta.x) + bfhi(gb.x) * v[1]); w.y = pk2(bflo(ta.y) + bflo(gb.y) * v[2], bfhi(ta.y) + bfhi(gb.y) * v[3]);
-                *(u32x2e*)(mg + (size_t)row * 1024 + col) = w; } }
+            EPI_LOOP_BJ { const int col = EPI_COL8(bj); const u32x4 ta = *(const u32x4*)(zg + (size_t)row * 2048 + col), gb = *(const u32x4*)(zg + (size_t)row * 2048 + 1024 + col);
+                *(u32x4*)(mg + (size_t)row * 1024 + col) = pack8(unlo(ta) + unlo(gb) * acc[ai][bj][m][0], unhi(ta) + unhi(gb) * acc[ai][bj][m][1]); } }
     }
 };
 struct EpiRes {
-    static constexpr bool PERM = false, AFTER_DRAIN = false;
+    static constexpr bool PERM = true, AFTER_DRAIN = false;
     const float* x; const float* meta; bool first;
-    float* out; float* hm; bf16_t* hb; float* ss;
+    bf16_t* hb; float* ss;
     __device__ __forceinline__ void operator()(const f32x4 (&acc)[2][2][4][2], const Unit& u, int wr, int wc, int fr, int fq) const {
         EPI_LOOP_ROWS { const int row = EPI_ROW(ai, m); const int b = row / L, t = row - b * L;
-            float* po = t < NMETA ? hm + (size_t)(b * NMETA + t) * D : out + ((size_t)b * SEQ + (t - NMETA)) * D;
-            const float* pi = first ? (t < NMETA ? meta + (size_t)t * D : x + ((size_t)b * SEQ + (t - NMETA)) * D) : po;
+            const float* pi = t < NMETA ? meta + (size_t)t * D : x + ((size_t)b * SEQ + (t - NMETA)) * D;
             float s = 0.f;
-            EPI_LOOP_COLS { const int col = EPI_COL(bj, n); const f32x4 v = *(const f32x4*)(pi + col) + acc[ai][bj][m][n];
-                *(f32x4*)(po + col) = v; u32x2e w; w.x = pk2(v[0], v[1]); w.y = pk2(v[2], v[3]); *(u32x2e*)(hb + (size_t)row * 1024 + col) = w;
-                s += (v[0] * v[0] + v[1] * v[1]) + (v[2] * v[2] + v[3] * v[3]); }
+            EPI_LOOP_BJ { const int col = EPI_COL8(bj); u32x4* ph = (u32x4*)(hb + (size_t)row * 1024 + col); f32x4 v0, v1;
+                if (first) { v0 = *(const f32x4*)(pi + col); v1 = *(const f32x4*)(pi + col + 4); } else { const u32x4 h = *ph; v0 = unlo(h); v1 = unhi(h); }
+                v0 = v0 + acc[ai][bj][m][0]; v1 = v1 + acc[ai][bj][m][1]; *ph = pack8(v0, v1);
+                s += ((v0[0] * v0[0] + v0[1] * v0[1]) + (v0[2] * v0[2] + v0[3] * v0[3])) + ((v1[0] * v1[0] + v1[1] * v1[1]) + (v1[2] * v1[2] + v1[3] * v1[3])); }
             s += __shfl_xor(s, 16); s += __shfl_xor(s, 32);
             if (fq == 0) ss[(size_t)row * 16 + u.pn * 4 + wc] = s; }
     }
 };
 struct EpiSw {
-    static constexpr bool PERM = false, AFTER_DRAIN = false;
+    static constexpr bool PERM = true, AFTER_DRAIN = false;
     const float* ss; bf16_t* act;
     __device__ __forceinline__ void operator()(const f32x4 (&acc)[2][2][4][2], const Unit& u, int wr, int wc, int fr, int fq) const {
         EPI_LOOP_ROWS { const int row = EPI_ROW(ai, m); const float rs = row_rstd(ss, row);
-#pragma unroll
-            for (int bj = 0; bj < 2; ++bj) { const f32x4 g = acc[ai][bj][m][0] * rs, up = acc[ai][bj][m][1] * rs; f32x4 a;
-#pragma unroll
-                for (int j = 0; j < 4; ++j) a[j] = g[j] * sigmoidf_(g[j]) * up[j];
-                const int oc = (u.pn * 256 + bj * 128 + wc * 32) / 2 + 4 * fq; u32x2e w; w.x = pk2(a[0], a[1]); w.y = pk2(a[2], a[3]);
-                *(u32x2e*)(act + (size_t)row * DFF + oc) = w; } }
+            EPI_LOOP_BJ { const f32x4 g = acc[ai][bj][m][0] * rs, up = acc[ai][bj][m][1] * rs; const f32x4 a = g * sig4(g) * up;
+                u32x2e w; w.x = pk2(a[0], a[1]); w.y = pk2(a[2], a[3]);
+                *(u32x2e*)(act + (size_t)row * DFF + (EPI_COL8(bj) >> 1)) = w; } }
     }
 };
 }
@@ -328,7 +326,7 @@
             const float* src = INP(p, 3) + (size_t)l * 1024 * 2976; const float* sp = n < 928 ? src + n : (n < 1024 ? nullptr : src + (n - 96));
             tr_item(sp, 2976, INP(p, 2) + l * 1024, kb * 64, (bf16*)(wl + W_IN) + (size_t)nb * 32 * 1024, 1024, scr, lane); continue; } r -= I_IN;
         if (r < I_UQ) { const int nblk = 48, kb = r / nblk, nb = r % nblk, n = nb * 32 + nl;
-            const float* src = INP(p, 8) + (size_t)l * 256 * 1536; const int sc = n < 1024 ? (n >> 6) * 96 + (n & 63) : ((n - 1024) >> 5) * 96 + 64 + (n & 31);
+            const float* src = INP(p, 8) + (size_t)l * 256 * 1536; const int pp = n & 31, rd = (pp & 4) ? 16 + 4 * (pp >> 3) + (pp & 3) : 4 * (pp >> 3) + (pp & 3); const int sc = n < 1024 ? (n >> 6) * 96 + (n & 63) : ((n - 1024) >> 5) * 96 + 64 + rd;
             tr_item(src + sc, 1536, nullptr, kb * 64, (bf16*)(wl + W_UQ) + (size_t)nb * 32 * 256, 256, scr, lane); continue; } r -= I_UQ;
         if (r < I_UKV) { const int nblk = 64, kb = r / nblk, nb = r % nblk, n = nb * 32 + nl;
             const float* src = INP(p, 9) + (size_t)l * 128 * 2048;
@@ -340,7 +338,7 @@
             const float* src = INP(p, 12) + (size_t)l * 1024 * 1024;
             tr_item(src + n, 1024, nullptr, kb * 64, (bf16*)(wl + W_O) + (size_t)nb * 32 * 1024, 1024, scr, lane); continue; } r -= I_O;
         if (r < I_GU) { const int nblk = 176, kb = r / nblk, nb = r % nblk;
-            const float* src = (nl < 16 ? INP(p, 14) : INP(p, 15)) + (size_t)l * 1024 * DFF + nb * 16 + (nl & 15);
+            const float* src = ((nl & 4) ? INP(p, 15) : INP(p, 14)) + (size_t)l * 1024 * DFF + nb * 16 + 4 * (nl >> 3) + (nl & 3);
             tr_item(src, DFF, INP(p, 13) + l * 1024, kb * 64, (bf16*)(wl + W_GU) + (size_t)nb * 32 * 1024, 1024, scr, lane); continue; } r -= I_GU;
         { const int nblk = 32, kb = r / nblk, nb = r % nblk, n = nb * 32 + nl;
             const float* src = INP(p, 16) + (size_t)l * DFF * 1024;
@@ -383,7 +381,7 @@
     int tid_ = threadIdx.x; asm volatile("" : "+v"(tid_));
     const int lane = tid_ & 63, wave = __builtin_amdgcn_readfirstlane(tid_ >> 6), gw = blockIdx.x * 8 + wave, NGW = gridDim.x * 8; (void)wave;
     unsigned char* ws = p.ws;
-    const bf16* Z1 = (const bf16*)(ws + WS_Z1); bf16* Y = (bf16*)(ws + WS_Y); bf16* CQ = (bf16*)(ws + WS_CQ); bf16* CKV = (bf16*)(ws + WS_CKV); bf16* KR = (bf16*)(ws + WS_KR);
+    const bf16* Z1 = (const bf16*)(ws + WS_Z1); bf16* Y = (bf16*)((unsigned char*)p.out + OUT_Y); bf16* CQ = (bf16*)((unsigned char*)p.out + OUT_CQ); bf16* CKV = (bf16*)((unsigned char*)p.out + OUT_CKV); bf16* KR = (bf16*)(ws + WS_KR);
     const float* cs = (const float*)(ws + WS_COS); const float* sn = (const float*)(ws + WS_SIN);
     const float* qg = INP(p, 6) + l * 256; const float* kg = INP(p, 7) + l * 128;
     const f32x4 qg4 = *(const f32x4*)(qg + 4 * lane); const float kg0 = kg[2 * lane], kg1 = kg[2 * lane + 1];
@@ -396,12 +394,13 @@
           const float s = wave_sum(a0 * a0 + a1 * a1); const float rs = rsqrtf(s * (1.0f / 128.0f) + EPS);
           *(unsigned*)(CKV + (size_t)m * 128 + 2 * lane) = pk2(a0 * rs * kg0, a1 * rs * kg1); }
         if (lane < 16) { const float x1 = bf1(z[896 + lane]), x2 = bf1(z[912 + lane]); const float c = cs[t * 16 + lane], s = sn[t * 16 + lane];
-          KR[(size_t)m * 32 + lane] = (bf16)(pk2(x1 * c - x2 * s, 0.f) & 0xffffu); KR[(size_t)m * 32 + 16 + lane] = (bf16)(pk2(x1 * s + x2 * c, 0.f) & 0xffffu); }
+          const int kp = 8 * (lane >> 2) + (lane & 3); KR[(size_t)m * 32 + kp] = (bf16)(pk2(x1 * c - x2 * s, 0.f) & 0xffffu); KR[(size_t)m * 32 + kp + 4] = (bf16)(pk2(x1 * s + x2 * c, 0.f) & 0xffffu); }
         { const int cnt = (t + 1) < win ? (t + 1) : win; float sum[8], cur[8];
           { const u32x4 v = *(const u32x4*)(z + 8 * lane); cur[0] = bflo(v.x); cur[1] = bfhi(v.x); cur[2] = bflo(v.y); cur[3] = bfhi(v.y); cur[4] = bflo(v.z); cur[5] = bfhi(v.z); cur[6] = bflo(v.w); cur[7] = bfhi(v.w); }
 #pragma unroll
           for (int e = 0; e < 8; ++e) sum[e] = cur[e];
-          for (int j = 1; j < cnt; ++j) { const u32x4 v = *(const u32x4*)(z - (size_t)j * 1024 + 8 * lane);
+#pragma unroll
+          for (int j = 1; j < 16; ++j) if (j < cnt) { const u32x4 v = *(const u32x4*)(z - (size_t)j * 1024 + 8 * lane);
               sum[0] += bflo(v.x); sum[1] += bfhi(v.x); sum[2] += bflo(v.y); sum[3] += bfhi(v.y); sum[4] += bflo(v.z); sum[5] += bfhi(v.z); sum[6] += bflo(v.w); sum[7] += bfhi(v.w); }
           const float ic = 1.0f / (float)cnt; u32x4 o;
           o.x = pk2(sum[0] * ic - cur[0], sum[1] * ic - cur[1]); o.y = pk2(sum[2] * ic - cur[2], sum[3] * ic - cur[3]);
@@ -412,12 +411,14 @@
 
 __device__ __forceinline__ void phase_final(const Params& p) {
     int tid_ = threadIdx.x; asm volatile("" : "+v"(tid_));
-    const int lane = tid_ & 63, wave = __builtin_amdgcn_readfirstlane(tid_ >> 6), gw = blockIdx.x * 8 + wave, NGW = gridDim.x * 8; (void)wave;
-    const float* ss = (const float*)(p.ws + WS_SS); const float* g = INP(p, 17);
+    const int lane = tid_ & 63, wave = __builtin_amdgcn_readfirstlane(tid_ >> 6), gw = blockIdx.x * 8 + wave, NGW = gridDim.x * 8;
+    const float* ss = (const float*)(p.ws + WS_SS); const float* g = INP(p, 17); const bf16* hb = (const bf16*)(p.ws + WS_HB);
+    const f32x4 g0 = *(const f32x4*)(g + 8 * lane), g1 = *(const f32x4*)(g + 8 * lane + 4), g2 = *(const f32x4*)(g + 512 + 8 * lane), g3 = *(const f32x4*)(g + 512 + 8 * lane + 4);
     for (int r = gw; r < NB * SEQ; r += NGW) { const int b = r / SEQ, t = r - b * SEQ; const int m = b * L + NMETA + t;
-        const float rs = row_rstd(ss, m); float* o = p.out + (size_t)r * D;
-#pragma unroll
-        for (int j = 0; j < 4; ++j) { const f32x4 v = *(const f32x4*)(o + 256 * j + 4 * lane), gg = *(const f32x4*)(g + 256 * j + 4 * lane); *(f32x4*)(o + 256 * j + 4 * lane) = v * rs * gg; } }
+        const float rs = row_rstd(ss, m); float* o = p.out + (size_t)r * D; const bf16* h = hb + (size_t)m * 1024;
+        const u32x4 a = *(const u32x4*)(h + 8 * lane), c2 = *(const u32x4*)(h + 512 + 8 * lane);
+        *(f32x4*)(o + 8 * lane) = pg8::unlo(a) * rs * g0; *(f32x4*)(o + 8 * lane + 4) = pg8::unhi(a) * rs * g1;
+        *(f32x4*)(o + 512 + 8 * lane) = pg8::unlo(c2) * rs * g2; *(f32x4*)(o + 512 + 8 * lane + 4) = pg8::unhi(c2) * rs * g3; }
 }
 
 namespace att {
@@ -500,6 +501,9 @@
 }
 }
 
+#ifndef DUP_MASK
+#define DUP_MASK 0
+#endif
 constexpr int LDS_BYTES = 131072 + 1024;
 __global__ void __launch_bounds__(512, 2) mk_fwd(Params p) {
     extern __shared__ __attribute__((aligned(16))) unsigned char lds_raw[];
@@ -511,58 +515,58 @@
 #define SEAM(k) do { if (IN(k) && IN((k) + 1)) { cg::this_grid().sync(); } } while (0)
     bf16* HB = (bf16*)(ws + WS_HB); float* SS = (float*)(ws + WS_SS); bf16* ZG = (bf16*)(ws + WS_ZG);
 
-    if (IN(0)) { prologue(p, lds); }
+    if (IN(0)) for (int rep_ = 0; rep_ < 1 + ((DUP_MASK >> 8) & 1); ++rep_) { if (rep_) cg::this_grid().sync(); prologue(p, lds); }
     SEAM(0);
     for (int l = 0; l < 2; ++l) {
         const int pb = 1 + 8 * l;
         unsigned char* wl = ws + WS_W + (size_t)l * W_LAYER;
-        if (IN(pb + 0)) {
+        if (IN(pb + 0)) for (int rep_ = 0; rep_ < 1 + ((DUP_MASK >> 0) & 1); ++rep_) { if (rep_) cg::this_grid().sync();
             pg8::Gemm g{HB, (const bf16*)(wl + W_IN), M, NZ, 1024}; pg8::StaticOrder S; S.init(M, NZ, G, (int)blockIdx.x);
             pg8::EpiZ E{SS, (bf16*)(ws + WS_Z1), ZG};
             pg8::gemm_phase<pg8::EpiZ, pg8::StaticOrder, true, true>(lds, g, S, E);
         }
         SEAM(pb + 0);
-        if (IN(pb + 1)) { phase_elem(p, l); }
+        if (IN(pb + 1)) for (int rep_ = 0; rep_ < 1 + ((DUP_MASK >> 1) & 1); ++rep_) { if (rep_) cg::this_grid().sync(); phase_elem(p, l); }
         SEAM(pb + 1);
-        if (IN(pb + 2)) {
-            { pg8::Gemm g{(const bf16*)(ws + WS_CQ), (const bf16*)(wl + W_UQ), M, 1536, 256}; pg8::StaticOrder S; S.init(M, 1536, G, (int)blockIdx.x);
+        if (IN(pb + 2)) for (int rep_ = 0; rep_ < 1 + ((DUP_MASK >> 2) & 1); ++rep_) { if (rep_) cg::this_grid().sync();
+            { pg8::Gemm g{(const bf16*)((unsigned char*)p.out + OUT_CQ), (const bf16*)(wl + W_UQ), M, 1536, 256}; pg8::StaticOrder S; S.init(M, 1536, G, (int)blockIdx.x);
               pg8::EpiQ E{(bf16*)(ws + WS_Q), (const float*)(ws + WS_COS), (const float*)(ws + WS_SIN)};
               pg8::gemm_phase<pg8::EpiQ, pg8::StaticOrder, true, true>(lds, g, S, E); }
-            { pg8::Gemm g{(const bf16*)(ws + WS_CKV), (const bf16*)(wl + W_UKV), M, 2048, 128}; pg8::StaticOrder S; S.init(M, 2048, G, (int)blockIdx.x);
+            { pg8::Gemm g{(const bf16*)((unsigned char*)p.out + OUT_CKV), (const bf16*)(wl + W_UKV), M, 2048, 128}; pg8::StaticOrder S; S.init(M, 2048, G, (int)blockIdx.x);
               pg8::EpiBf E{(bf16*)(ws + WS_KV), 2048};
               pg8::gemm_phase<pg8::EpiBf, pg8::StaticOrder, true, true>(lds, g, S, E); }
-            { pg8::Gemm g{(const bf16*)(ws + WS_Y), (const bf16*)(wl + W_C), M, 1024, 512}; pg8::StaticOrder S; S.init(M, 1024, G, (int)blockIdx.x);
+            { pg8::Gemm g{(const bf16*)((unsigned char*)p.out + OUT_Y), (const bf16*)(wl + W_C), M, 1024, 512}; pg8::StaticOrder S; S.init(M, 1024, G, (int)blockIdx.x);
               pg8::EpiTA E{ZG};
               pg8::gemm_phase<pg8::EpiTA, pg8::StaticOrder, true, true>(lds, g, S, E); }
         }
         SEAM(pb + 2);
-        if (IN(pb + 3)) {
+        if (IN(pb + 3)) for (int rep_ = 0; rep_ < 1 + ((DUP_MASK >> 3) & 1); ++rep_) { if (rep_) cg::this_grid().sync();
             for (int bh = blockIdx.x; bh < NB * NH; bh += G)
                 for (int qi = 8; qi >= 0; --qi)
-                    att::attn_unit(lds, (const bf16*)(ws + WS_Q), (const bf16*)(ws + WS_KV), (const bf16*)(ws + WS_KR), (bf16*)(ws + WS_AO), bh / NH, bh % NH, qi);
+                    att::attn_unit(lds, (const bf16*)(ws + WS_Q), (const bf16*)(ws + WS_KV), (const bf16*)(ws + WS_KR), (bf16*)((unsigned char*)p.out + OUT_AO), bh / NH, bh % NH, qi);
         }
         SEAM(pb + 3);
-        if (IN(pb + 4)) {
-            pg8::Gemm g{(const bf16*)(ws + WS_AO), (const bf16*)(wl + W_PB), M, 1024, 1024}; pg8::StaticOrder S; S.init(M, 1024, G, (int)blockIdx.x);
+        if (IN(pb + 4)) for (int rep_ = 0; rep_ < 1 + ((DUP_MASK >> 4) & 1); ++rep_) { if (rep_) cg::this_grid().sync();
+            pg8::Gemm g{(const bf16*)((unsigned char*)p.out + OUT_AO), (const bf16*)(wl + W_PB), M, 1024, 1024}; pg8::StaticOrder S; S.init(M, 1024, G, (int)blockIdx.x);
             pg8::EpiMG E{ZG, (bf16*)(ws + WS_MG)};
             pg8::gemm_phase<pg8::EpiMG, pg8::StaticOrder, true, true>(lds, g, S, E);
         }
         SEAM(pb + 4);
-        if (IN(pb + 5)) {
+        if (IN(pb + 5)) for (int rep_ = 0; rep_ < 1 + (((DUP_MASK >> 5) & 1) && l == 0 ? 1 : 0); ++rep_) { if (rep_) cg::this_grid().sync();
             pg8::Gemm g{(const bf16*)(ws + WS_MG), (const bf16*)(wl + W_O), M, 1024, 1024}; pg8::StaticOrder S; S.init(M, 1024, G, (int)blockIdx.x);
-            pg8::EpiRes E{INP(p, 0), INP(p, 1), l == 0, p.out, (float*)(ws + WS_HM), HB, SS};
+            pg8::EpiRes E{INP(p, 0), INP(p, 1), l == 0, HB, SS};
             pg8::gemm_phase<pg8::EpiRes, pg8::StaticOrder, true, true>(lds, g, S, E);
         }
         SEAM(pb + 5);
-        if (IN(pb + 6)) {
+        if (IN(pb + 6)) for (int rep_ = 0; rep_ < 1 + ((DUP_MASK >> 6) & 1); ++rep_) { if (rep_) cg::this_grid().sync();
             pg8::Gemm g{HB, (const bf16*)(wl + W_GU), M, 2 * DFF, 1024}; pg8::StaticOrder S; S.init(M, 2 * DFF, G, (int)blockIdx.x);
             pg8::EpiSw E{SS, (bf16*)(ws + WS_ACT)};
             pg8::gemm_phase<pg8::EpiSw, pg8::StaticOrder, true, true>(lds, g, S, E);
         }
         SEAM(pb + 6);
-        if (IN(pb + 7)) {
+        if (IN(pb + 7)) for (int rep_ = 0; rep_ < 1 + ((DUP_MASK >> 7) & 1); ++rep_) { if (rep_) cg::this_grid().sync();
             pg8::Gemm g{(const bf16*)(ws + WS_ACT), (const bf16*)(wl + W_D), M, 1024, DFF}; pg8::StaticOrder S; S.init(M, 1024, G, (int)blockIdx.x);
-            pg8::EpiRes E{INP(p, 0), INP(p, 1), false, p.out, (float*)(ws + WS_HM), HB, SS};
+            pg8::EpiRes E{INP(p, 0), INP(p, 1), false, HB, SS};
             pg8::gemm_phase<pg8::EpiRes, pg8::StaticOrder, true, true>(lds, g, S, E);
         }
         SEAM(pb + 7);
```

Result: faster. 3.900 ms (-10.4%).
